# Kernel tuning notes

Measured on AMD Instinct MI355X. Metric: run time of the kernel, lower is better.

Reference implementation:

```python
"""Hybrid bidirectional encoder trunk: DEPTH post-norm (DeepNorm) layers.

Each layer:  x <- LN(a*x + 0.5*SwiGLU_1(x))                     (macaron half-step FFN)
             x <- LN(a*x + W_out [A | B | C | D](x W_in))          (parallel head groups)
             x <- LN(a*x + 0.5*SwiGLU_2(x))                     (macaron half-step FFN)
with a = (2*DEPTH)^(1/4).  Head groups (4 heads x 64 = 256 output channels each):
  A: windowed GQA (|t-s| <= 128, banded 128-blocks), learned per-head sink logit, ALiBi
  B: multi-head latent attention (low-rank q / kv, decoupled rotary key), dense bidirectional
  C: GQA with per-head RMS-normalised q/k and 2-D axial rotary over the (t//64, t%64) grid
  D: differential attention (softmax1 - lambda*softmax2) with ALiBi and per-head RMSNorm
Input x: (BATCH, SEQ, D_MODEL) float32.  Output: (BATCH, SEQ, D_MODEL).
"""
import math
import jax, jax.numpy as jnp
from jax import lax

D_MODEL = 1024
BATCH = 2
SEQ = 16384
DEPTH = 4

HEAD_DIM = 64
BLK = 128
GRID_W = 64
WIN_HEADS = 4
WIN_KV_HEADS = 2
WINDOW = 128
MLA_HEADS = 4
MLA_Q_RANK = 256
MLA_KV_RANK = 128
MLA_NOPE = 64
MLA_ROPE = 32
MLA_V = 64
AX_HEADS = 4
AX_KV_HEADS = 2
DIFF_HEADS = 4
DIFF_QK = 32
DIFF_V = 64
A_COLS = (WIN_HEADS + 2 * WIN_KV_HEADS) * HEAD_DIM
B_COLS = MLA_Q_RANK + MLA_KV_RANK + MLA_ROPE
C_COLS = (AX_HEADS + 2 * AX_KV_HEADS) * HEAD_DIM
D_COLS = DIFF_HEADS * (4 * DIFF_QK + DIFF_V)
N_IN = A_COLS + B_COLS + C_COLS + D_COLS
D_MIX = WIN_HEADS * HEAD_DIM + MLA_HEADS * MLA_V + AX_HEADS * HEAD_DIM + DIFF_HEADS * DIFF_V
D_FF = 2816
ROPE_BASE = 10000.0
NORM_EPS = 1e-5
NEG_INF = -1e30


def _layer_norm(x, g, b):
    xf = x.astype(jnp.float32)
    mu = jnp.mean(xf, -1, keepdims=True)
    xc = xf - mu
    var = jnp.mean(xc * xc, -1, keepdims=True)
    y = xc * lax.rsqrt(var + NORM_EPS) * g.astype(jnp.float32) + b.astype(jnp.float32)
    return y.astype(x.dtype)


def _rms_norm(x, g):
    xf = x.astype(jnp.float32)
    y = xf * lax.rsqrt(jnp.mean(xf * xf, -1, keepdims=True) + NORM_EPS)
    return (y * g.astype(jnp.float32)).astype(x.dtype)


def _swiglu(h, w_gu, w_down):
    gate, up = jnp.split(h @ w_gu, 2, axis=-1)
    return (jax.nn.silu(gate) * up) @ w_down


def _alibi_slopes(n):
    return 2.0 ** (-8.0 * (jnp.arange(n, dtype=jnp.float32) + 1.0) / n)


def _rope_angles(pos, dim):
    inv = ROPE_BASE ** (-jnp.arange(0, dim, 2, dtype=jnp.float32) / dim)
    ang = pos.astype(jnp.float32)[:, None] * inv[None, :]
    return jnp.cos(ang), jnp.sin(ang)


def _apply_rope(x, cos, sin):
    c = cos[:, None, :]
    s = sin[:, None, :]
    x1, x2 = jnp.split(x.astype(jnp.float32), 2, axis=-1)
    return jnp.concatenate([x1 * c - x2 * s, x1 * s + x2 * c], -1).astype(x.dtype)


def _dense_attention(q, k, v, scale):
    B, S, Hq, Dk = q.shape
    Hkv = k.shape[2]
    G = Hq // Hkv
    nb = S // BLK
    qb = q.reshape(B, nb, BLK, Hkv, G, Dk).transpose(1, 0, 2, 3, 4, 5)

    def block(qi):
        s = jnp.einsum('bqhgd,bkhd->bhgqk', qi, k).astype(jnp.float32) * scale
        p = jax.nn.softmax(s, axis=-1)
        return jnp.einsum('bhgqk,bkhd->bqhgd', p.astype(v.dtype), v)

    o = lax.map(block, qb)
    return o.transpose(1, 0, 2, 3, 4, 5).reshape(B, S, Hq * v.shape[-1])


def _mixer_window(a, sink, slopes):
    B, S, _ = a.shape
    nb = S // BLK
    G = WIN_HEADS // WIN_KV_HEADS
    q, k, v = jnp.split(a, [WIN_HEADS * HEAD_DIM, (WIN_HEADS + WIN_KV_HEADS) * HEAD_DIM], axis=-1)
    qb = q.reshape(B, nb, BLK, WIN_KV_HEADS, G, HEAD_DIM)

    def band(t):
        tp = jnp.pad(t.reshape(B, S, WIN_KV_HEADS, HEAD_DIM), ((0, 0), (BLK, BLK), (0, 0), (0, 0)))
        tp = tp.reshape(B, nb + 2, BLK, WIN_KV_HEADS, HEAD_DIM)
        return jnp.concatenate([tp[:, :-2], tp[:, 1:-1], tp[:, 2:]], axis=2)

    kw = band(k)
    vw = band(v)
    s = jnp.einsum('bnqhgd,bnkhd->bnhgqk', qb, kw).astype(jnp.float32) * (HEAD_DIM ** -0.5)
    dist = jnp.abs(jnp.arange(BLK)[:, None] - jnp.arange(3 * BLK)[None, :] + BLK)
    kpos = jnp.arange(nb)[:, None] * BLK - BLK + jnp.arange(3 * BLK)[None, :]
    allowed = (dist <= WINDOW)[None] & ((kpos >= 0) & (kpos < S))[:, None, :]
    bias = -slopes.reshape(WIN_KV_HEADS, G, 1, 1) * dist.astype(jnp.float32)
    s = jnp.where(allowed[None, :, None, None], s + bias, NEG_INF)
    sink_logit = jnp.broadcast_to(sink.astype(jnp.float32).reshape(1, 1, WIN_KV_HEADS, G, 1, 1),
                                  s.shape[:-1] + (1,))
    p = jax.nn.softmax(jnp.concatenate([s, sink_logit], axis=-1), axis=-1)[..., :-1]
    o = jnp.einsum('bnhgqk,bnkhd->bnqhgd', p.astype(vw.dtype), vw)
    return o.reshape(B, S, WIN_HEADS * HEAD_DIM)


def _mixer_mla(b, q_norm_g, w_uq, kv_norm_g, w_ukv, pos):
    B, S, _ = b.shape
    c_q, c_kv, k_rope = jnp.split(b, [MLA_Q_RANK, MLA_Q_RANK + MLA_KV_RANK], axis=-1)
    q = (_rms_norm(c_q, q_norm_g) @ w_uq).reshape(B, S, MLA_HEADS, MLA_NOPE + MLA_ROPE)
    kv = (_rms_norm(c_kv, kv_norm_g) @ w_ukv).reshape(B, S, MLA_HEADS, MLA_NOPE + MLA_V)
    cos, sin = _rope_angles(pos, MLA_ROPE)
    q = jnp.concatenate([q[..., :MLA_NOPE], _apply_rope(q[..., MLA_NOPE:], cos, sin)], axis=-1)
    k_r = _apply_rope(k_rope[:, :, None, :], cos, sin)
    k = jnp.concatenate([kv[..., :MLA_NOPE], jnp.broadcast_to(k_r, (B, S, MLA_HEADS, MLA_ROPE))], axis=-1)
    v = kv[..., MLA_NOPE:]
    return _dense_attention(q, k, v, (MLA_NOPE + MLA_ROPE) ** -0.5)


def _mixer_axial(c, q_g, k_g):
    B, S, _ = c.shape
    q, k, v = jnp.split(c, [AX_HEADS * HEAD_DIM, (AX_HEADS + AX_KV_HEADS) * HEAD_DIM], axis=-1)
    q = _rms_norm(q.reshape(B, S, AX_HEADS, HEAD_DIM), q_g)
    k = _rms_norm(k.reshape(B, S, AX_KV_HEADS, HEAD_DIM), k_g)
    v = v.reshape(B, S, AX_KV_HEADS, HEAD_DIM)
    rows = S // GRID_W
    row = jnp.repeat(jnp.arange(rows, dtype=jnp.int32), GRID_W)
    col = jnp.tile(jnp.arange(GRID_W, dtype=jnp.int32), rows)
    half = HEAD_DIM // 2
    cr, sr = _rope_angles(row, half)
    cc, sc = _rope_angles(col, half)

    def axial(t):
        return jnp.concatenate([_apply_rope(t[..., :half], cr, sr), _apply_rope(t[..., half:], cc, sc)], axis=-1)

    return _dense_attention(axial(q), axial(k), v, HEAD_DIM ** -0.5)


def _mixer_diff(d, lam_params, subln_g, slopes, layer_idx):
    B, S, _ = d.shape
    H = DIFF_HEADS
    q, k, v = jnp.split(d, [H * 2 * DIFF_QK, H * 4 * DIFF_QK], axis=-1)
    q = q.reshape(B, S, H, 2, DIFF_QK)
    k = k.reshape(B, S, H, 2, DIFF_QK)
    v = v.reshape(B, S, H, DIFF_V)
    lam_init = 0.8 - 0.6 * math.exp(-0.3 * layer_idx)
    lp = lam_params.astype(jnp.float32)
    lam = jnp.exp(jnp.sum(lp[0] * lp[1])) - jnp.exp(jnp.sum(lp[2] * lp[3])) + lam_init
    nb = S // BLK
    qb = q.reshape(B, nb, BLK, H, 2, DIFF_QK).transpose(1, 0, 2, 3, 4, 5)
    kpos = jnp.arange(S)
    scale = DIFF_QK ** -0.5

    def block(args):
        qi, i = args
        tq = i * BLK + jnp.arange(BLK)
        dist = jnp.abs(tq[:, None] - kpos[None, :]).astype(jnp.float32)
        bias = -slopes[:, None, None] * dist
        s = jnp.einsum('bqhmd,bkhmd->bhmqk', qi, k).astype(jnp.float32) * scale + bias[None, :, None]
        p = jax.nn.softmax(s, axis=-1)
        w = p[:, :, 0] - lam * p[:, :, 1]
        return jnp.einsum('bhqk,bkhd->bqhd', w.astype(v.dtype), v)

    o = lax.map(block, (qb, jnp.arange(nb)))
    o = o.transpose(1, 0, 2, 3, 4).reshape(B, S, H, DIFF_V)
    o = _rms_norm(o, subln_g) * (1.0 - lam_init)
    return o.reshape(B, S, H * DIFF_V)


def _token_mixers(h, w_in, sink, mla_q_norm, mla_w_uq, mla_kv_norm, mla_w_ukv,
                  ax_q_norm, ax_k_norm, diff_lambda, diff_subln, w_out, layer_idx):
    S = h.shape[1]
    proj = h @ w_in
    a, b, c, d = jnp.split(proj, [A_COLS, A_COLS + B_COLS, A_COLS + B_COLS + C_COLS], axis=-1)
    pos = jnp.arange(S, dtype=jnp.int32)
    slopes = _alibi_slopes(WIN_HEADS + DIFF_HEADS)
    o_a = _mixer_window(a, sink, slopes[:WIN_HEADS])
    o_b = _mixer_mla(b, mla_q_norm, mla_w_uq, mla_kv_norm, mla_w_ukv, pos)
    o_c = _mixer_axial(c, ax_q_norm, ax_k_norm)
    o_d = _mixer_diff(d, diff_lambda, diff_subln, slopes[WIN_HEADS:], layer_idx)
    return jnp.concatenate([o_a, o_b, o_c, o_d], axis=-1) @ w_out


def setup_inputs(seed: int = 0) -> dict:
    key = jax.random.key(seed)
    ks = jax.random.split(key, 20)
    f32 = jnp.float32
    beta = (8 * DEPTH) ** -0.25

    def nrm(k, shape, scale):
        return jax.random.normal(k, shape, f32) * scale

    return {
        "x": nrm(ks[0], (BATCH, SEQ, D_MODEL), 1.0),
        "w_in": nrm(ks[1], (DEPTH, D_MODEL, N_IN), D_MODEL ** -0.5),
        "win_sink": nrm(ks[2], (DEPTH, WIN_HEADS), 0.5),
        "mla_q_norm": 1.0 + nrm(ks[3], (DEPTH, MLA_Q_RANK), 0.02),
        "mla_w_uq": nrm(ks[4], (DEPTH, MLA_Q_RANK, MLA_HEADS * (MLA_NOPE + MLA_ROPE)), MLA_Q_RANK ** -0.5),
        "mla_kv_norm": 1.0 + nrm(ks[5], (DEPTH, MLA_KV_RANK), 0.02),
        "mla_w_ukv": nrm(ks[6], (DEPTH, MLA_KV_RANK, MLA_HEADS * (MLA_NOPE + MLA_V)), MLA_KV_RANK ** -0.5),
        "ax_q_norm": 1.0 + nrm(ks[7], (DEPTH, HEAD_DIM), 0.02),
        "ax_k_norm": 1.0 + nrm(ks[8], (DEPTH, HEAD_DIM), 0.02),
        "diff_lambda": nrm(ks[9], (DEPTH, 4, DIFF_QK), 0.1),
        "diff_subln": 1.0 + nrm(ks[10], (DEPTH, DIFF_V), 0.02),
        "w_out": nrm(ks[11], (DEPTH, D_MIX, D_MODEL), beta * D_MIX ** -0.5),
        "ffn_w_gu": nrm(ks[12], (DEPTH, 2, D_MODEL, 2 * D_FF), D_MODEL ** -0.5),
        "ffn_w_down": nrm(ks[13], (DEPTH, 2, D_FF, D_MODEL), beta * D_FF ** -0.5),
        "ln_g": 1.0 + nrm(ks[14], (DEPTH, 3, D_MODEL), 0.02),
        "ln_b": nrm(ks[15], (DEPTH, 3, D_MODEL), 0.02),
    }


def reference(x, w_in, win_sink, mla_q_norm, mla_w_uq, mla_kv_norm, mla_w_ukv,
              ax_q_norm, ax_k_norm, diff_lambda, diff_subln, w_out,
              ffn_w_gu, ffn_w_down, ln_g, ln_b):
    alpha = (2 * DEPTH) ** 0.25
    for l in range(DEPTH):
        x = _layer_norm(alpha * x + 0.5 * _swiglu(x, ffn_w_gu[l, 0], ffn_w_down[l, 0]), ln_g[l, 0], ln_b[l, 0])
        mix = _token_mixers(x, w_in[l], win_sink[l], mla_q_norm[l], mla_w_uq[l], mla_kv_norm[l], mla_w_ukv[l],
                            ax_q_norm[l], ax_k_norm[l], diff_lambda[l], diff_subln[l], w_out[l], l)
        x = _layer_norm(alpha * x + mix, ln_g[l, 1], ln_b[l, 1])
        x = _layer_norm(alpha * x + 0.5 * _swiglu(x, ffn_w_gu[l, 1], ffn_w_down[l, 1]), ln_g[l, 2], ln_b[l, 2])
    return x
```

## Files before the change

### kernel.hip

```cpp
#include <hip/hip_runtime.h>
#include <hip/hip_cooperative_groups.h>
#include <cstdio>
#include <cstdint>
#include <cmath>
namespace cg = cooperative_groups;
namespace pg8 {
#define PG8_LAS __attribute__((address_space(3)))
typedef unsigned short bf16_t;
typedef short bf16x8 __attribute__((ext_vector_type(8)));
typedef float f32x4 __attribute__((ext_vector_type(4)));
typedef unsigned u32x4 __attribute__((ext_vector_type(4)));
constexpr int BM = 256, BK = 64, HALF = 128, HTB = HALF * BK * 2  , STAGE_BYTES = 8 * HTB, NXCD = 8, WGM = 8;

__host__ __device__ __forceinline__ int lds_byte(int r, int c) { const int st = (r >> 4) * 2 + (c >> 5), rr = r & 15, cc = c & 31, ob = rr * 64 + cc * 2; return st * 1024 + (ob ^ (((ob >> 9) & 1) << 5)); }
__host__ __device__ __forceinline__ void stage_rc(int b, int& R, int& C) { const int st = b / 1024, sb = b % 1024, swz = sb ^ (((sb >> 9) & 1) << 5); R = (st >> 1) * 16 + swz / 64; C = (st & 1) * 32 + (swz % 64) / 2; }
__host__ __device__ __forceinline__ int perm32(int rho) { const int n = rho >> 4, i = rho & 15; return 8 * (i >> 2) + 4 * n + (i & 3); }

struct Unit { int pm, pn; };
struct Gemm { const bf16_t* A; const bf16_t* Bt; int M, N, K; };

struct StaticOrder {
    int nM, nN, nwg, G, c;
    __host__ __device__ void init(int M, int N, int G_, int c_) { nM = M / BM; nN = N / BM; nwg = nM * nN; G = G_; c = c_; }
    __host__ __device__ bool next(int i, Unit& u) const {
// ... 214 lines not shown
            const char* a1 = cA + (size_t)(t + 1) * kstep;
            const char* a2 = last ? nA : cA + (size_t)(t + 2) * kstep; const char* b2 = last ? nB : cB + (size_t)(t + 2) * kstep;
            const char* a3 = a2 + kstep; const char* b3 = b2 + kstep;
            if (last && has_next) S.a_ready(nxt);
            if constexpr (SP2) {
            PG8_LDB(B0, 0, 0); PG8_LDB(B1, 0, 1); PG8_SCHED; PG8_LDA(At, 0, 0); PG8_STAGE(PG8_SA(1, 1), a1 + hstep, voffA);
            PG8_WAIT_V(8); PG8_WAIT_L(0); PG8_BAR; PG8_MMA(0, 0, At, B0); PG8_MMA(0, 1, At, B1); PG8_BAR; PG8_SCHED;
            PG8_LDA(At, 0, 1); PG8_STAGE(PG8_SB(0, 0), b2, voffB); PG8_STAGE(PG8_SB(0, 1), b2 + hstep, voffB); PG8_STAGE(PG8_SA(0, 0), a2, voffA);
            PG8_WAIT_V(8); PG8_WAIT_L(0); PG8_BAR; PG8_MMA(1, 0, At, B0); PG8_MMA(1, 1, At, B1); PG8_BAR; PG8_SCHED;
            PG8_LDB(B0, 1, 0); PG8_LDB(B1, 1, 1); PG8_SCHED; PG8_LDA(At, 1, 0); PG8_STAGE(PG8_SA(0, 1), a2 + hstep, voffA);
            PG8_WAIT_V(8); PG8_WAIT_L(0); PG8_BAR; PG8_MMA(0, 0, At, B0); PG8_MMA(0, 1, At, B1); PG8_BAR; PG8_SCHED;
            PG8_LDA(At, 1, 1); PG8_STAGE(PG8_SB(1, 0), b3, voffB); PG8_STAGE(PG8_SB(1, 1), b3 + hstep, voffB); PG8_STAGE(PG8_SA(1, 0), a3, voffA);
            PG8_WAIT_V(8); PG8_WAIT_L(0); PG8_BAR; PG8_MMA(1, 0, At, B0); PG8_MMA(1, 1, At, B1); PG8_BAR; PG8_SCHED;
            } else {
            PG8_LDB(B0, 0, 0); PG8_SCHED; PG8_LDA(At, 0, 0); PG8_STAGE(PG8_SA(1, 1), a1 + hstep, voffA);
            PG8_WAIT_L(8); PG8_BAR; PG8_WAIT_L(0); PG8_MMA(0, 0, At, B0); PG8_BAR; PG8_SCHED;
            PG8_LDB(B1, 0, 1); PG8_STAGE(PG8_SB(0, 0), b2, voffB);
            PG8_BAR; PG8_WAIT_L(0); PG8_MMA(0, 1, At, B1); PG8_BAR;
            PG8_LDA(At, 0, 1); PG8_STAGE(PG8_SA(0, 0), a2, voffA);
            PG8_BAR; PG8_WAIT_L(0); PG8_MMA(1, 0, At, B0); PG8_BAR; PG8_SCHED;
            PG8_STAGE(PG8_SB(0, 1), b2 + hstep, voffB);
            PG8_WAIT_V(6); PG8_BAR; PG8_MMA(1, 1, At, B1); PG8_BAR;
            PG8_LDB(B0, 1, 0); PG8_SCHED; PG8_LDA(At, 1, 0); PG8_STAGE(PG8_SA(0, 1), a2 + hstep, voffA);
            PG8_WAIT_L(8); PG8_BAR; PG8_WAIT_L(0); PG8_MMA(0, 0, At, B0); PG8_BAR; PG8_SCHED;
            PG8_LDB(B1, 1, 1); PG8_STAGE(PG8_SB(1, 0), b3, voffB);
            PG8_BAR; PG8_WAIT_L(0); PG8_MMA(0, 1, At, B1); PG8_BAR;
            PG8_LDA(At, 1, 1); PG8_STAGE(PG8_SA(1, 0), a3, voffA);
            PG8_BAR; PG8_WAIT_L(0); PG8_MMA(1, 0, At, B0); PG8_BAR; PG8_SCHED;
            PG8_STAGE(PG8_SB(1, 1), b3 + hstep, voffB);
            PG8_WAIT_V(6); PG8_BAR; PG8_MMA(1, 1, At, B1); PG8_BAR;
            }
        }
        if constexpr (ALIGN_EPI) { if (wr == 0) PG8_BAR; }
        if constexpr (!Epi::AFTER_DRAIN) { E(acc, cur, wr, wc, fr, fq); S.done(cur); }
        if (!has_next) break;
#pragma unroll
        for (int a = 0; a < 2; ++a)
#pragma unroll
            for (int b = 0; b < 2; ++b)
#pragma unroll
                for (int m = 0; m < 4; ++m)
#pragma unroll
                    for (int n = 0; n < 2; ++n) acc[a][b][m][n] = (f32x4){0.f, 0.f, 0.f, 0.f};
        cur = nxt; cA = nA; cB = nB; ++ui;
        if constexpr (ALIGN_EPI) { if (wr == 1) PG8_BAR; }
    }
    PG8_WAIT_V(0);
    if constexpr (!ALIGN_EPI) { if (wr == 0) PG8_BAR; }
    PG8_BAR;
    if constexpr (Epi::AFTER_DRAIN) { E.fused(acc, cur, wr, wc, fr, fq, lds, wid, lane); S.done(cur); }
#undef PG8_SA
#undef PG8_SB
#undef PG8_STAGE
#undef PG8_LDA
#undef PG8_LDB
#undef PG8_MMA
#undef PG8_WAIT_V
#undef PG8_WAIT_L
#undef PG8_BAR
#undef PG8_SCHED
}
}
#define LAS __attribute__((address_space(3)))
typedef unsigned short bf16_t;
typedef short bf16x8 __attribute__((ext_vector_type(8)));
typedef short s16x4 __attribute__((ext_vector_type(4)));
typedef float f32x4 __attribute__((ext_vector_type(4)));
typedef float f32x16 __attribute__((ext_vector_type(16)));
typedef unsigned u32x4 __attribute__((ext_vector_type(4)));
typedef unsigned u32x2 __attribute__((ext_vector_type(2)));
typedef float f32x2_t __attribute__((ext_vector_type(2)));
typedef __bf16 bf16x2_t __attribute__((ext_vector_type(2)));

constexpr int NB = 2, SEQ = 16384, T = NB * SEQ, DM = 1024, DEPTH = 4, DFF = 2816, NGU = 2 * DFF;
constexpr int NIN_SRC = 2208, NPROJ = 3328;
constexpr int PA = 0, PC = 512, PD = 1024, PCQ = 1792, PCKV = 2048, PKR = 2176, PQUP = 2208, PKVUP = 2592, PEND = 3104;
constexpr float LOG2E = 1.4426950408889634f;
constexpr float NORM_EPS = 1e-5f;
constexpr int NWAVES = 8, NTHREADS = 512;
constexpr int LDS_BYTES = 147456;

constexpr size_t MiB = 1u << 20;
constexpr size_t WS_WGU = 0, WS_WD = 88 * MiB, WS_WIN = 132 * MiB, WS_WOUT = 158 * MiB, WS_XB = 166 * MiB;
constexpr size_t WS_H = 230 * MiB, WS_PROJ = 230 * MiB, WS_QB = 438 * MiB, WS_KB = 462 * MiB, WS_VB = 486 * MiB, WS_MIX = 502 * MiB, WS_AUG = 566 * MiB, WS_CTL = 568 * MiB, WS_KMAX = WS_CTL, WS_C12 = WS_CTL + 4096, WS_STATS = WS_CTL + 1 * MiB, CTL_BYTES = 4 * MiB, WS_END = 572 * MiB;
constexpr int C12_L = 2 * NGU + NPROJ;
constexpr size_t C2_OFF = (size_t)DEPTH * C12_L;
static_assert(pg8::EPI_WS_XB == WS_XB && pg8::EPI_WS_STATS == WS_STATS && pg8::EPI_T == T, "part1's copies of the workspace map");
static_assert(WS_C12 + 2 * C2_OFF * 4 <= WS_STATS && WS_STATS + (size_t)12 * T * 8 <= WS_CTL + CTL_BYTES, "control region");
constexpr size_t WGU_L = (size_t)2 * NGU * DM, WGU_F = (size_t)NGU * DM;
constexpr size_t WD_L = (size_t)2 * DM * DFF, WD_F = (size_t)DM * DFF;
constexpr size_t WIN_L = (size_t)NPROJ * DM, WOUT_L = (size_t)DM * DM;

struct Params {
    const float* x; const float* w_in; const float* win_sink; const float* mla_q_norm; const float* mla_w_uq; const float* mla_kv_norm; const float* mla_w_ukv;
    const float* ax_q_norm; const float* ax_k_norm; const float* diff_lambda; const float* diff_subln; const float* w_out; const float* ffn_w_gu; const float* ffn_w_down;
    const float* ln_g; const float* ln_b;
    float* out; unsigned char* ws;
    float lam_init[4];
    float inv32[16];
};

typedef const __attribute__((address_space(4))) Params* KP;
#define GETP(name) KP name = (KP)__builtin_amdgcn_kernarg_segment_ptr(); asm volatile("" : "+s"(name))

__device__ __forceinline__ int tid_fresh() { int t = threadIdx.x; asm volatile("" : "+v"(t)); return t; }
__device__ __forceinline__ unsigned pkbf(float lo, float hi) { f32x2_t v = {lo, hi}; bf16x2_t b = __builtin_convertvector(v, bf16x2_t); return __builtin_bit_cast(unsigned, b); }
__device__ __forceinline__ float bflo(unsigned w) { return __builtin_bit_cast(float, w << 16); }
__device__ __forceinline__ float bfhi(unsigned w) { return __builtin_bit_cast(float, w & 0xffff0000u); }
__device__ __forceinline__ float wave_sum(float v) {
#pragma unroll
    for (int o = 1; o < 64; o <<= 1) v += __shfl_xor(v, o);
    return v;
}
__device__ __forceinline__ void unpack8(const u32x4 w, float (&v)[8]) {
    v[0] = bflo(w.x); v[1] = bfhi(w.x); v[2] = bflo(w.y); v[3] = bfhi(w.y); v[4] = bflo(w.z); v[5] = bfhi(w.z); v[6] = bflo(w.w); v[7] = bfhi(w.w);
}
__device__ __forceinline__ u32x4 pack8(const float (&v)[8]) { u32x4 w; w.x = pkbf(v[0], v[1]); w.y = pkbf(v[2], v[3]); w.z = pkbf(v[4], v[5]); w.w = pkbf(v[6], v[7]); return w; }

__device__ __forceinline__ void transpose_item(const float* __restrict__ W, int ldw, int src_col0, float scale, bf16_t* __restrict__ WT, int K, int dst_row0, int k0, LAS float* scr, int lane,
                                               const float* __restrict__ lng, const float* __restrict__ lnb, float* c1, float* c2) {
    if (src_col0 < 0) {
        const int c = lane & 7;
#pragma unroll
        for (int j = 0; j < 4; ++j) { const int n = (lane >> 3) + 8 * j; *(u32x4*)(WT + (size_t)(dst_row0 + n) * K + k0 + 8 * c) = (u32x4){0u, 0u, 0u, 0u}; }
        return;
    }
    float a1 = 0.f, a2 = 0.f;
#pragma unroll
    for (int i = 0; i < 32; ++i) { const int kk = 2 * i + (lane >> 5); float w = W[(size_t)(k0 + kk) * ldw + src_col0 + (lane & 31)] * scale;
        if (lng) { a2 = fmaf(lnb[k0 + kk], w, a2); w *= lng[k0 + kk]; a1 += bflo(pkbf(w, 0.f)); }
        scr[kk * 33 + (lane & 31)] = w; }
    asm volatile("s_waitcnt lgkmcnt(0)" ::: "memory");
    const int c = lane & 7;
#pragma unroll
    for (int j = 0; j < 4; ++j) { const int n = (lane >> 3) + 8 * j; const LAS float* s = scr + (8 * c) * 33 + n;
        u32x4 o; o.x = pkbf(s[0 * 33], s[1 * 33]); o.y = pkbf(s[2 * 33], s[3 * 33]); o.z = pkbf(s[4 * 33], s[5 * 33]); o.w = pkbf(s[6 * 33], s[7 * 33]);
        *(u32x4*)(WT + (size_t)(dst_row0 + n) * K + k0 + 8 * c) = o; }
    asm volatile("s_waitcnt lgkmcnt(0)" ::: "memory");
    if (lng) { a1 += __shfl_xor(a1, 32); a2 += __shfl_xor(a2, 32);
        if (lane < 32) { atomicAdd(c1 + dst_row0 + lane, a1); atomicAdd(c2 + dst_row0 + lane, a2); } }
}

__device__ __forceinline__ void phase0(KP p, LAS unsigned char* lds, int vcu, int G) {
    const int tid = tid_fresh(), lane = tid & 63, wave = __builtin_amdgcn_readfirstlane(tid >> 6);
    LAS float* scr = (LAS float*)(lds + wave * 16384);
    const int gw = vcu * NWAVES + wave, NGW = G * NWAVES;
    bf16_t* wgu = (bf16_t*)(p->ws + WS_WGU); bf16_t* wd = (bf16_t*)(p->ws + WS_WD); bf16_t* win = (bf16_t*)(p->ws + WS_WIN); bf16_t* wout = (bf16_t*)(p->ws + WS_WOUT);
    float* c12 = (float*)(p->ws + WS_C12);
    constexpr int I_GU = 176 * 16, I_WD = 32 * 44, I_IN = 104 * 16, I_OUT = 32 * 16, I_CMP = 128 * 14;
    constexpr int I_LAYER = 2 * I_GU + 2 * I_WD + I_IN + I_OUT + I_CMP;
    for (int it = gw; it < DEPTH * I_LAYER; it += NGW) {
        const int l = it / I_LAYER; int r = it % I_LAYER;
        if (r < 2 * I_GU) { const int f = r / I_GU; r %= I_GU; const int nb = r / 16, kb = r % 16; const int n0 = 32 * nb;
            const int pn = n0 >> 8, bj = (n0 >> 7) & 1, i0 = n0 & 127;
            const int s = 3 * l + 2 * f - 1;
            transpose_item(p->ffn_w_gu + ((size_t)l * 2 + f) * DM * NGU, NGU, bj * DFF + 128 * pn + i0, 1.f, wgu + l * WGU_L + f * WGU_F, DM, n0, 64 * kb, scr, lane,
                           s >= 0 ? p->ln_g + s * DM : nullptr, s >= 0 ? p->ln_b + s * DM : nullptr, c12 + l * C12_L + f * NGU, c12 + C2_OFF + l * C12_L + f * NGU); continue; }
        r -= 2 * I_GU;
        if (r < 2 * I_WD) { const int f = r / I_WD; r %= I_WD; const int nb = r / 44, kb = r % 44;
            transpose_item(p->ffn_w_down + ((size_t)l * 2 + f) * DFF * DM, DM, 32 * nb, 1.f, wd + l * WD_L + f * WD_F, DFF, 32 * nb, 64 * kb, scr, lane, nullptr, nullptr, nullptr, nullptr); continue; }
        r -= 2 * I_WD;
        if (r < I_IN) { const int nb = r / 16, kb = r % 16; const int n0 = 32 * nb; int src; float sc = 1.f;
            if (n0 < PC) { src = n0; if (n0 < 256) sc = 0.125f; }
            else if (n0 < PD) src = 928 + (n0 - PC);
            else if (n0 < PCQ) { src = 1440 + (n0 - PD); if (n0 - PD < 256) sc = 0.17677669529663687f; }
            else if (n0 < PCKV) src = 512 + (n0 - PCQ);
            else if (n0 < PKR) src = 768 + (n0 - PCKV);
            else if (n0 < PQUP) src = 896;
            else if (n0 < PEND) continue;
            else src = -1;
// ... 342 lines not shown
        const int qrow = q0 + wid * 32 + r32;
        const size_t tok0 = (size_t)b * SEQ;
        bf16_t* orow = mix + (tok0 + qrow) * DM;
        f32x16 O0, O1; float M, L;
        if (type == 0) {
            const int bD = idx >> 8, hD = ((idx >> 6) & 3) ^ (bD ? 3 : 0);
            const size_t tokD = (size_t)bD * SEQ;
            bf16_t* orowD = mix + (tokD + qrow) * DM;
            const float slope = __builtin_amdgcn_exp2f(-(float)(5 + hD));
            const bf16_t* base = proj + tokD * NPROJ + PD;
            const int d0 = q0 / 64;
            LAS float* asave = (LAS float*)(lds + 65536) + tid;
#pragma unroll 1
            for (int mp = 0; mp < 2; ++mp) {
                const bf16_t* Qm = base + 64 * hD + 32 * mp; const bf16_t* Km = base + 256 + 64 * hD + 32 * mp; const bf16_t* Vm = base + 512 + 64 * hD;
                flash_pass<32, 1, true>(lds, Qm, NPROJ, Km, NPROJ, Vm, NPROJ, aug + 16 * hD, q0, d0, 4, 0, 4, slope, O0, O1, M, L);
                float qn2 = 0.f;
                { const u32x4* qr = (const u32x4*)(Qm + (size_t)qrow * NPROJ);
#pragma unroll
                  for (int c = 0; c < 4; ++c) { float v[8]; unpack8(qr[c], v);
#pragma unroll
                      for (int e = 0; e < 8; ++e) qn2 += v[e] * v[e]; } }
                const float kmax = sqrtf(__builtin_bit_cast(float, ((const unsigned*)(p->ws + WS_KMAX))[l * 16 + bD * 8 + hD * 2 + mp]));
                float dc = (sqrtf(qn2) * kmax * 1.001f + 40.f - M) / slope;
                dc = fminf(fmaxf(dc, 0.f), 1.0e8f);
#pragma unroll
                for (int o = 1; o < 64; o <<= 1) dc = fmaxf(dc, __shfl_xor(dc, o));
                LAS float* red = (LAS float*)(lds + ATT_LDS + 16384);
                if (lane == 0) red[wid] = dc;
                __syncthreads();
#pragma unroll
                for (int w = 0; w < 8; ++w) dc = fmaxf(dc, red[w]);
                __syncthreads();
                const int dci = (int)dc + 1;
                const int lo_key = q0 - dci - 63;
                int ktlo = lo_key <= 0 ? 0 : (lo_key + 63) / 64; int kthi = (q0 + 255 + dci) / 64; if (kthi > SEQ / 64 - 1) kthi = SEQ / 64 - 1;
                if (ktlo > d0) ktlo = d0; if (kthi < d0 + 3) kthi = d0 + 3;
                if (((kthi - ktlo + 1) & 1) != 0) { if (ktlo > 0) --ktlo; else ++kthi; }
                const int nR = kthi - (d0 + 3), nL = d0 - ktlo;
                if (nR + nL > 0) flash_pass<32, 1, false>(lds, Qm, NPROJ, Km, NPROJ, Vm, NPROJ, aug + 16 * hD, q0, d0 + 4, nR, ktlo, nR + nL, slope, O0, O1, M, L);
                if (mp == 0) { const float i1 = 1.f / xhalf_sum(L);
#pragma unroll
                    for (int i = 0; i < 16; ++i) { asave[(2 * i) * NTHREADS] = O0[i] * i1; asave[(2 * i + 1) * NTHREADS] = O1[i] * i1; } }
            }
            const float i2 = lam / xhalf_sum(L);
            float ss = 0.f;
            f32x16 A0, A1;
#pragma unroll
            for (int i = 0; i < 16; ++i) { A0[i] = asave[(2 * i) * NTHREADS] - O0[i] * i2; A1[i] = asave[(2 * i + 1) * NTHREADS] - O1[i] * i2; ss += A0[i] * A0[i] + A1[i] * A1[i]; }
            ss = xhalf_sum(ss);
            const float rs = one_m_li / sqrtf(ss * (1.f / 64.f) + NORM_EPS);
            const float* sg = p->diff_subln + l * 64;
#pragma unroll
            for (int i = 0; i < 16; ++i) { const int dv = (i & 3) + 8 * (i >> 2) + 4 * hi; A0[i] *= rs * sg[dv]; A1[i] *= rs * sg[32 + dv]; }
            store_o(orowD + 768 + 64 * hD, A0, A1, hi);
        } else if (type == 1) {
            flash_pass<96, 0>(lds, qb + tok0 * 384 + 96 * hd, 384, kb + tok0 * 384 + 96 * hd, 384, vb + tok0 * 256 + 64 * hd, 256, nullptr, q0, q0 / 64, SEQ / 64 - q0 / 64, 0, SEQ / 64, 0.f, O0, O1, M, L);
            const float il = 1.f / xhalf_sum(L);
#pragma unroll
            for (int i = 0; i < 16; ++i) { O0[i] *= il; O1[i] *= il; }
            store_o(orow + 256 + 64 * hd, O0, O1, hi);
        } else if (type == 2) {
            const bf16_t* base = proj + tok0 * NPROJ + PC; const int hk = hd >> 1;
            flash_pass<64, 0>(lds, base + 64 * hd, NPROJ, base + 256 + 64 * hk, NPROJ, base + 384 + 64 * hk, NPROJ, nullptr, q0, q0 / 64, SEQ / 64 - q0 / 64, 0, SEQ / 64, 0.f, O0, O1, M, L);
            const float il = 1.f / xhalf_sum(L);
#pragma unroll
            for (int i = 0; i < 16; ++i) { O0[i] *= il; O1[i] *= il; }
            store_o(orow + 512 + 64 * hd, O0, O1, hi);
        } else {
            const bf16_t* base = proj + tok0 * NPROJ + PA; const int hk = hd >> 1;
            const float slope = __builtin_amdgcn_exp2f(-(float)(1 + hd));
            const int kt0 = (q0 >= 128) ? (q0 - 128) / 64 : 0; int kt1 = (q0 + 256 + 128) / 64; if (kt1 > SEQ / 64) kt1 = SEQ / 64;
            flash_pass<64, 2>(lds, base + 64 * hd, NPROJ, base + 256 + 64 * hk, NPROJ, base + 384 + 64 * hk, NPROJ, nullptr, q0, kt0, kt1 - kt0, 0, kt1 - kt0, slope, O0, O1, M, L);
            const float sink = p->win_sink[l * 4 + hd];
            const float il = 1.f / (xhalf_sum(L) + __builtin_amdgcn_exp2f((sink - M) * LOG2E));
#pragma unroll
            for (int i = 0; i < 16; ++i) { O0[i] *= il; O1[i] *= il; }
            store_o(orow + 64 * hd, O0, O1, hi);
        }
    }
}
}

#define GRID_SYNC() do { asm volatile("s_waitcnt vmcnt(0) lgkmcnt(0)" ::: "memory"); grid.sync(); __builtin_amdgcn_fence(__ATOMIC_ACQUIRE, "agent"); } while (0)
#ifndef PH_MASK
#define PH_MASK 255
#endif
__global__ void __launch_bounds__(NTHREADS, 2) mega_fwd(Params p_by_value) {
    extern __shared__ __attribute__((aligned(16))) unsigned char lds_raw[];
    cg::grid_group grid = cg::this_grid();
    LAS unsigned char* lds = (LAS unsigned char*)lds_raw;
#define VCU(G_, bx_) (((G_) % 8 == 0) ? ((bx_) % 8) * ((G_) / 8) + (bx_) / 8 : (bx_))
    const float alpha = 1.681792830507429f;
#define STATS(s_) ((float*)(p->ws + WS_STATS) + (size_t)(s_) * T * 2)
#define C1(l_, off_) ((const float*)(p->ws + WS_C12) + (l_) * C12_L + (off_))
#define C2(l_, off_) ((const float*)(p->ws + WS_C12) + C2_OFF + (l_) * C12_L + (off_))

    if (PH_MASK & 1) { GETP(p); const int G = gridDim.x, bx = blockIdx.x; phase0(p, lds, VCU(G, bx), G); }
    GRID_SYNC();
#pragma unroll 1
    for (int li = 0; li < DEPTH; ++li) {
#pragma unroll 1
        for (int fi = 0; fi < 2; ++fi) {
            if (fi == 1) {
                if (PH_MASK & 2) { GETP(p); int l = li; asm volatile("" : "+s"(l)); const int G = gridDim.x, bx = blockIdx.x;
                  pg8::Gemm g{(const bf16_t*)(p->ws + WS_XB), (const bf16_t*)(p->ws + WS_WIN) + l * WIN_L, T, NPROJ, DM}; pg8::StaticOrder S; S.init(T, NPROJ, G, bx);
                  pg8::EpiStoreBf16LN E{(bf16_t*)(p->ws + WS_PROJ), NPROJ, STATS(3 * l), C1(l, 2 * NGU), C2(l, 2 * NGU)};
                  pg8::gemm_phase<pg8::EpiStoreBf16LN, pg8::StaticOrder, true, true>(lds, g, S, E); }
                GRID_SYNC();
                if (PH_MASK & 4) { GETP(p); int l = li; asm volatile("" : "+s"(l)); const int G = gridDim.x, bx = blockIdx.x; prep_phase(p, l, VCU(G, bx), G); }
                GRID_SYNC();
                if (PH_MASK & 8) { GETP(p); int l = li; asm volatile("" : "+s"(l)); const int G = gridDim.x, bx = blockIdx.x; att::attn_phase(p, l, (LAS char*)lds, VCU(G, bx), G); }
                GRID_SYNC();
                if (PH_MASK & 16) { GETP(p); int l = li; asm volatile("" : "+s"(l)); const int G = gridDim.x, bx = blockIdx.x;
                  pg8::Gemm g{(const bf16_t*)(p->ws + WS_MIX), (const bf16_t*)(p->ws + WS_WOUT) + l * WOUT_L, T, DM, DM}; pg8::StaticOrder S; S.init(T, DM, G, bx);
                  pg8::EpiResidLN<true> E{nullptr, p->out, p->ws, p->ln_g + (3 * l) * DM, p->ln_b + (3 * l) * DM, 3 * l, alpha, 1.0f};
                  pg8::gemm_phase<pg8::EpiResidLN<true>, pg8::StaticOrder, true, true>(lds, g, S, E); }
                GRID_SYNC();
            }
            if (PH_MASK & 64) { GETP(p); int l = li, f = fi; asm volatile("" : "+s"(l), "+s"(f)); const int G = gridDim.x, bx = blockIdx.x;
              const int s = 3 * l + 2 * f - 1;
              pg8::Gemm g{(const bf16_t*)(p->ws + WS_XB), (const bf16_t*)(p->ws + WS_WGU) + l * WGU_L + f * WGU_F, T, NGU, DM}; pg8::StaticOrder S; S.init(T, NGU, G, bx);
              if (s >= 0) { pg8::EpiSwiGLULN<true> E{(bf16_t*)(p->ws + WS_H), DFF, STATS(s), C1(l, f * NGU), C2(l, f * NGU)};
                            pg8::gemm_phase<pg8::EpiSwiGLULN<true>, pg8::StaticOrder, true, true>(lds, g, S, E); }
              else { pg8::EpiSwiGLULN<false> E{(bf16_t*)(p->ws + WS_H), DFF, nullptr, C1(l, f * NGU), C2(l, f * NGU)};
                     pg8::gemm_phase<pg8::EpiSwiGLULN<false>, pg8::StaticOrder, true, true>(lds, g, S, E); } }
            GRID_SYNC();
            if (PH_MASK & 128) { GETP(p); int l = li, f = fi; asm volatile("" : "+s"(l), "+s"(f)); const int G = gridDim.x, bx = blockIdx.x;
              const int s = 3 * l + 2 * f - 1;
              pg8::Gemm g{(const bf16_t*)(p->ws + WS_H), (const bf16_t*)(p->ws + WS_WD) + l * WD_L + f * WD_F, T, DM, DFF}; pg8::StaticOrder S; S.init(T, DM, G, bx);
              if (s >= 0) { pg8::EpiResidLN<true> E{nullptr, p->out, p->ws, p->ln_g + s * DM, p->ln_b + s * DM, s, alpha, 0.5f};
                            pg8::gemm_phase<pg8::EpiResidLN<true>, pg8::StaticOrder, true, true>(lds, g, S, E); }
              else { pg8::EpiResidLN<false> E{p->x, p->out, p->ws, nullptr, nullptr, -1, alpha, 0.5f};
                     pg8::gemm_phase<pg8::EpiResidLN<false>, pg8::StaticOrder, true, true>(lds, g, S, E); } }
            GRID_SYNC();
        }
    }
    if (PH_MASK & 32) { GETP(p); const int G = gridDim.x, bx = blockIdx.x;
      ln_phase(p->out, (bf16_t*)(p->ws + WS_XB), p->ln_g + (3 * DEPTH - 1) * DM, p->ln_b + (3 * DEPTH - 1) * DM, VCU(G, bx), G); }
}

extern "C" void kernel_launch(void* const* d_in, const int* in_sizes, int n_in, void* d_out, int out_size, void* d_ws, size_t ws_size, hipStream_t stream) {
    static int grid = 0;
    if (grid == 0) {
        if (n_in != 16 || in_sizes[0] != T * DM || out_size != T * DM || ws_size < WS_END) { fprintf(stderr, "kernel_launch: unexpected shapes (n_in %d, in0 %d, out %d, ws %zu); nothing launched\n", n_in, n_in > 0 ? in_sizes[0] : -1, out_size, ws_size); grid = -1; return; }
        int dev = 0, cus = 0, per_cu = 0;
        hipGetDevice(&dev); hipDeviceGetAttribute(&cus, hipDeviceAttributeMultiprocessorCount, dev);
        if (hipFuncSetAttribute((const void*)mega_fwd, hipFuncAttributeMaxDynamicSharedMemorySize, LDS_BYTES) != hipSuccess) { fprintf(stderr, "kernel_launch: hipFuncSetAttribute failed\n"); grid = -1; return; }
        if (hipOccupancyMaxActiveBlocksPerMultiprocessor(&per_cu, (const void*)mega_fwd, NTHREADS, LDS_BYTES) != hipSuccess || per_cu < 1) { fprintf(stderr, "kernel_launch: occupancy query gave %d\n", per_cu); per_cu = 1; }
        (void)hipGetLastError();
        grid = cus * 1;
    }
    if (grid < 0) return;
    Params p{};
    p.x = (const float*)d_in[0]; p.w_in = (const float*)d_in[1]; p.win_sink = (const float*)d_in[2]; p.mla_q_norm = (const float*)d_in[3]; p.mla_w_uq = (const float*)d_in[4];
    p.mla_kv_norm = (const float*)d_in[5]; p.mla_w_ukv = (const float*)d_in[6]; p.ax_q_norm = (const float*)d_in[7]; p.ax_k_norm = (const float*)d_in[8]; p.diff_lambda = (const float*)d_in[9];
    p.diff_subln = (const float*)d_in[10]; p.w_out = (const float*)d_in[11]; p.ffn_w_gu = (const float*)d_in[12]; p.ffn_w_down = (const float*)d_in[13]; p.ln_g = (const float*)d_in[14]; p.ln_b = (const float*)d_in[15];
    p.out = (float*)d_out; p.ws = (unsigned char*)d_ws;
    for (int l = 0; l < 4; ++l) p.lam_init[l] = (float)(0.8 - 0.6 * exp(-0.3 * (double)l));
    for (int i = 0; i < 16; ++i) p.inv32[i] = (float)pow(10000.0, -(double)i / 16.0);
    if (hipMemsetAsync((char*)d_ws + WS_CTL, 0, CTL_BYTES, stream) != hipSuccess) { fprintf(stderr, "kernel_launch: hipMemsetAsync of the control region failed\n"); return; }
    void* args[] = {&p};
    hipError_t e = hipLaunchCooperativeKernel((const void*)mega_fwd, dim3(grid), dim3(NTHREADS), args, LDS_BYTES, stream);
    if (e != hipSuccess) fprintf(stderr, "kernel_launch: cooperative launch failed: %s (grid %d)\n", hipGetErrorString(e), grid);
}
```

Baseline: 17.59 ms.

## Replace cooperative grid sync with hierarchical per-XCD atomic barrier

Swaps the cooperative-groups grid.sync between phases of the persistent megakernel for a two-level barrier. Blocks first gather per XCD, using counters keyed by the hardware XCC id, then one representative per XCD meets at a top-level counter. Participant counts are discovered once at startup and cached in a reserved LDS slot. The aim is less cross-die atomic contention at each of the many phase boundaries. In exchange it adds spin loops with a timeout escape, and it relies on the barrier counters in the workspace being reset between launches and on the reserved LDS tail not being used by the phases.

```diff
diff --git a/kernel.hip b/kernel.hip
--- a/kernel.hip
+++ b/kernel.hip
@@ -320,10 +320,11 @@
 
 constexpr size_t MiB = 1u << 20;
 constexpr size_t WS_WGU = 0, WS_WD = 88 * MiB, WS_WIN = 132 * MiB, WS_WOUT = 158 * MiB, WS_XB = 166 * MiB;
-constexpr size_t WS_H = 230 * MiB, WS_PROJ = 230 * MiB, WS_QB = 438 * MiB, WS_KB = 462 * MiB, WS_VB = 486 * MiB, WS_MIX = 502 * MiB, WS_AUG = 566 * MiB, WS_CTL = 568 * MiB, WS_KMAX = WS_CTL, WS_C12 = WS_CTL + 4096, WS_STATS = WS_CTL + 1 * MiB, CTL_BYTES = 4 * MiB, WS_END = 572 * MiB;
+constexpr size_t WS_H = 230 * MiB, WS_PROJ = 230 * MiB, WS_QB = 438 * MiB, WS_KB = 462 * MiB, WS_VB = 486 * MiB, WS_MIX = 502 * MiB, WS_AUG = 566 * MiB, WS_CTL = 568 * MiB, WS_KMAX = WS_CTL, WS_C12 = WS_CTL + 4096, WS_BAR = WS_CTL + 512 * 1024, WS_STATS = WS_CTL + 1 * MiB, CTL_BYTES = 4 * MiB, WS_END = 572 * MiB;
 constexpr int C12_L = 2 * NGU + NPROJ;
 constexpr size_t C2_OFF = (size_t)DEPTH * C12_L;
 static_assert(pg8::EPI_WS_XB == WS_XB && pg8::EPI_WS_STATS == WS_STATS && pg8::EPI_T == T, "part1's copies of the workspace map");
+static_assert(WS_C12 + 2 * C2_OFF * 4 <= WS_BAR && WS_BAR + 3456 * 4 <= WS_STATS, "control region");
 static_assert(WS_C12 + 2 * C2_OFF * 4 <= WS_STATS && WS_STATS + (size_t)12 * T * 8 <= WS_CTL + CTL_BYTES, "control region");
 constexpr size_t WGU_L = (size_t)2 * NGU * DM, WGU_F = (size_t)NGU * DM;
 constexpr size_t WD_L = (size_t)2 * DM * DFF, WD_F = (size_t)DM * DFF;
@@ -832,7 +833,77 @@
 }
 }
 
-#define GRID_SYNC() do { asm volatile("s_waitcnt vmcnt(0) lgkmcnt(0)" ::: "memory"); grid.sync(); __builtin_amdgcn_fence(__ATOMIC_ACQUIRE, "agent"); } while (0)
+#define XB_TMO      128
+#define XB_XCNT(j)  (256  + 64 * (j))
+#define XB_XSUB(j)  (1280 + 64 * (j))
+#define XB_XGEN(j)  (2304 + 64 * (j))
+#define XB_TOP      3328
+#define XB_TOPGEN   3392
+#define XCD_BAR_WORDS 3456
+#define XB_SPIN_CAP (1u << 18)
+
+__device__ __forceinline__ unsigned xb_ld(unsigned* p)              { return __hip_atomic_load(p, __ATOMIC_RELAXED, __HIP_MEMORY_SCOPE_AGENT); }
+__device__ __forceinline__ unsigned xb_add(unsigned* p, unsigned v) { return __hip_atomic_fetch_add(p, v, __ATOMIC_RELAXED, __HIP_MEMORY_SCOPE_AGENT); }
+__device__ __forceinline__ unsigned xb_xcc_id() { return (unsigned)__builtin_amdgcn_s_getreg((3 << 11) | 20) & 0xFu; }
+#define XB_SPIN(cond, bar) do { unsigned _sp = 0; while (cond) { __builtin_amdgcn_s_sleep(1); \
+    if ((++_sp & 255u) == 0u) { if (xb_ld(&(bar)[XB_TMO])) break; if (_sp > XB_SPIN_CAP) { atomicAdd(&(bar)[XB_TMO], 1u); break; } } } } while (0)
+
+struct XcdBarrier {
+    unsigned* bar; unsigned x;
+    volatile LAS unsigned* st;
+};
+
+__device__ __forceinline__ XcdBarrier xcd_barrier_post(unsigned* bar, volatile LAS unsigned* st) {
+    XcdBarrier b; b.bar = bar; b.x = xb_xcc_id(); b.st = st;
+    if (threadIdx.x == 0) (void)xb_add(&bar[XB_XCNT(b.x)], 1u);
+    return b;
+}
+__device__ __forceinline__ void xcd_barrier_complete(unsigned* bar, unsigned x, unsigned& nloc, unsigned& nx) {
+    const unsigned G = gridDim.x * gridDim.y * gridDim.z;
+    unsigned sum, cnt, mine, sp = 0u;
+    for (;;) {
+        sum = 0u; cnt = 0u; mine = 0u;
+#pragma unroll
+        for (unsigned j = 0; j < 16; ++j) { const unsigned c = xb_ld(&bar[XB_XCNT(j)]); sum += c; cnt += (c > 0u) ? 1u : 0u; mine = (j == x) ? c : mine; }
+        if (sum == G) break;
+        __builtin_amdgcn_s_sleep(1);
+        if ((++sp & 255u) == 0u) { if (xb_ld(&bar[XB_TMO])) break; if (sp > XB_SPIN_CAP) { atomicAdd(&bar[XB_TMO], 1u); break; } }
+    }
+    nloc = mine > 0u ? mine : 1u; nx = cnt > 0u ? cnt : 1u;
+}
+
+__device__ __forceinline__ void xcd_barrier(const XcdBarrier& b) {
+    asm volatile("s_waitcnt vmcnt(0)" ::: "memory");
+    __syncthreads();
+    if (threadIdx.x == 0) {
+        unsigned* bar = b.bar;
+        __builtin_amdgcn_s_waitcnt(0);
+        unsigned nloc = b.st[0], nx = b.st[1];
+        if (nloc == 0u) { xcd_barrier_complete(bar, b.x, nloc, nx); b.st[0] = nloc; b.st[1] = nx; }
+        const unsigned old = xb_add(&bar[XB_XSUB(b.x)], 1u);
+        const unsigned gen = old / nloc;
+        if (old + 1u == (gen + 1u) * nloc) {
+            __builtin_amdgcn_fence(__ATOMIC_RELEASE, "agent");
+            asm volatile("s_waitcnt vmcnt(0)" ::: "memory");
+            const unsigned og = xb_add(&bar[XB_TOP], 1u);
+            const unsigned tg = og / nx;
+            if (og + 1u == (tg + 1u) * nx) xb_add(&bar[XB_TOPGEN], 1u);
+            else XB_SPIN(xb_ld(&bar[XB_TOPGEN]) == tg, bar);
+            __builtin_amdgcn_fence(__ATOMIC_ACQUIRE, "agent");
+            xb_add(&bar[XB_XGEN(b.x)], 1u);
+            asm volatile("s_waitcnt vmcnt(0)" ::: "memory");
+        } else {
+            XB_SPIN(xb_ld(&bar[XB_XGEN(b.x)]) == gen, bar);
+            __builtin_amdgcn_fence(__ATOMIC_ACQUIRE, "agent");
+            asm volatile("s_waitcnt vmcnt(0)" ::: "memory");
+        }
+    }
+    __syncthreads();
+}
+
+#define GRID_SYNC_CG() do { asm volatile("s_waitcnt vmcnt(0) lgkmcnt(0)" ::: "memory"); grid.sync(); __builtin_amdgcn_fence(__ATOMIC_ACQUIRE, "agent"); } while (0)
+#define XB_ST ((volatile LAS unsigned*)(lds + LDS_BYTES - 64))
+#define GRID_SYNC() do { GETP(pb_); XcdBarrier xb_; xb_.bar = (unsigned*)(pb_->ws + WS_BAR); xb_.x = xb_xcc_id(); xb_.st = XB_ST; xcd_barrier(xb_); } while (0)
 #ifndef PH_MASK
 #define PH_MASK 255
 #endif
@@ -846,8 +917,11 @@
 #define C1(l_, off_) ((const float*)(p->ws + WS_C12) + (l_) * C12_L + (off_))
 #define C2(l_, off_) ((const float*)(p->ws + WS_C12) + C2_OFF + (l_) * C12_L + (off_))
 
+    if (threadIdx.x < 16) ((LAS unsigned*)(lds + LDS_BYTES - 64))[threadIdx.x] = 0u;
+    __syncthreads();
+    { GETP(p); (void)xcd_barrier_post((unsigned*)(p->ws + WS_BAR), XB_ST); }
     if (PH_MASK & 1) { GETP(p); const int G = gridDim.x, bx = blockIdx.x; phase0(p, lds, VCU(G, bx), G); }
-    GRID_SYNC();
+    GRID_SYNC_CG();
 #pragma unroll 1
     for (int li = 0; li < DEPTH; ++li) {
 #pragma unroll 1
```

Result: faster. 16.32 ms (-7.2%).
